# Optimization experiments

Hardware: AMD Instinct MI355X
Metric: run time of the kernel (lower is better)

## Reference

```python
"""Hybrid streaming encoder: one inference step of DEPTH layers for two request groups sharing weights.

Each layer (single mixer sub-layer, parallel branches, Griffin-style gated merge):
  xn = RMSNorm(h);  [u_a,g_a | q_b,k_b,v_b,g_b | f_c,q_c,i_c,g_c | m_a,m_b,m_c] = xn @ w_in
  A: multi-scale trailing mean pooling (windows 2/4/8/16 on 4 channel groups) minus token,
     per-group linear map, per-channel scale
  B: stick-breaking attention (QK-norm, no softmax, no positions, strictly causal)
  C: HGRN2 gated linear recurrence with state expansion (chunkwise, exact per-token)
  y_b = mixer_b * silu(g_b);  h <- h + (sum_b sigmoid(m_b) * (y_b @ w_branch[b])) @ w_out
16 learned meta tokens are prepended to the prompt streams and dropped from y_prompt.

Inputs:
  x_prompt (BATCH, SEQ, D_MODEL), x_sample (DEC_BATCH, DEC_SEQ, D_MODEL)
  cache_k, cache_v (DEPTH, DEC_BATCH, PAST_LEN, SB_HEADS, SB_HEAD_DIM)   post-QK-norm keys, values
  state_pool (DEPTH, DEC_BATCH, POOL_MAX-1, MIX_WIDTH)                  last 15 pooling-branch input rows
  state_hgrn (DEPTH, DEC_BATCH, HG_HEADS, HG_DK, HG_DV)                 HGRN2 matrix state
Returns the tuple:
  y_prompt (BATCH, SEQ, D_MODEL), y_sample (DEC_BATCH, DEC_SEQ, D_MODEL),
  k_prompt, v_prompt (DEPTH, BATCH, N_META+SEQ, SB_HEADS, SB_HEAD_DIM),
  pool_prompt (DEPTH, BATCH, POOL_MAX-1, MIX_WIDTH), hgrn_prompt (DEPTH, BATCH, HG_HEADS, HG_DK, HG_DV),
  k_sample, v_sample (DEPTH, DEC_BATCH, DEC_SEQ, SB_HEADS, SB_HEAD_DIM),
  pool_sample (DEPTH, DEC_BATCH, POOL_MAX-1, MIX_WIDTH), hgrn_sample (DEPTH, DEC_BATCH, HG_HEADS, HG_DK, HG_DV)
"""
import jax
import jax.numpy as jnp
from jax import lax

D_MODEL = 1024
BATCH = 8
SEQ = 2048
DEPTH = 2
DEC_BATCH = 32
DEC_SEQ = 64
PAST_LEN = 2048

CHUNK = 64
N_META = 16
MIX_WIDTH = 1024
POOL_WINDOWS = (2, 4, 8, 16)
POOL_GROUPS = len(POOL_WINDOWS)
POOL_GROUP_WIDTH = MIX_WIDTH // POOL_GROUPS
POOL_MAX = max(POOL_WINDOWS)
SB_HEADS = 8
SB_HEAD_DIM = MIX_WIDTH // SB_HEADS
SB_SCALE = SB_HEAD_DIM ** -0.5
QBLK = 128
HG_HEADS = 8
HG_DK = 128
HG_DV = MIX_WIDTH // HG_HEADS
N_BRANCH = 3
N_SPLIT = 13
EPS = 1e-6
LB_FLOOR = 1e-30


def rms_norm(x, g):
    xf = x.astype(jnp.float32)
    y = xf * lax.rsqrt(jnp.mean(xf * xf, axis=-1, keepdims=True) + EPS)
    return (y * g.astype(jnp.float32)).astype(x.dtype)


def pool_mixer(u, prefix, pos0, w_group, scale):
    '''u (B,L,W); prefix (B,POOL_MAX-1,W) = preceding rows (zeros at stream start).
    Trailing mean over w frames (count = frames available), minus the token itself.'''
    b, l, _ = u.shape
    p = POOL_MAX - 1
    full = jnp.concatenate([prefix.astype(u.dtype), u], axis=1)
    csum = jnp.pad(jnp.cumsum(full.astype(jnp.float32), axis=1), ((0, 0), (1, 0), (0, 0)))
    pos = (pos0 + jnp.arange(l)).astype(jnp.float32)
    hi = csum[:, p + 1:p + 1 + l]
    means = []
    for gi, w in enumerate(POOL_WINDOWS):
        sl = slice(gi * POOL_GROUP_WIDTH, (gi + 1) * POOL_GROUP_WIDTH)
        lo = csum[:, p + 1 - w:p + 1 - w + l, sl]
        cnt = jnp.minimum(pos + 1.0, float(w))
        means.append((hi[..., sl] - lo) / cnt[None, :, None])
    pooled = jnp.stack(means, axis=2)
    diff = pooled - u.astype(jnp.float32).reshape(b, l, POOL_GROUPS, POOL_GROUP_WIDTH)
    y = jnp.einsum('blgc,gce->blge', diff.astype(u.dtype), w_group).reshape(b, l, MIX_WIDTH)
    return y * scale, full[:, -p:]


def stick_breaking(q, k, v, q_pos0):
    '''q (B,Lq,H,d); k,v (B,Lk,H,d). Key positions 0..Lk-1, query positions q_pos0+i.
    A[t,s] = sigmoid(z_ts) * prod_{s<j<t} (1 - sigmoid(z_tj)), s < t.'''
    b, lq, h, d = q.shape
    lk = k.shape[1]
    qb = min(QBLK, lq)
    nblk = -(-lq // qb)
    qp = jnp.pad(q, ((0, 0), (0, nblk * qb - lq), (0, 0), (0, 0)))
    qblocks = qp.reshape(b, nblk, qb, h, d).transpose(1, 0, 2, 3, 4)
    kpos = jnp.arange(lk)

    def block(args):
        qblk, start = args
        z = jnp.einsum('bqhd,bkhd->bhqk', qblk, k).astype(jnp.float32) * SB_SCALE
        qpos = q_pos0 + start + jnp.arange(qb)
        mask = kpos[None, :] < qpos[:, None]
        log_keep = jnp.where(mask, jax.nn.log_sigmoid(-z), 0.0)
        later = lax.cumsum(log_keep, axis=3, reverse=True) - log_keep
        wts = jnp.where(mask, jnp.exp(jax.nn.log_sigmoid(z) + later), 0.0)
        return jnp.einsum('bhqk,bkhd->bqhd', wts.astype(v.dtype), v)

    out = lax.map(block, (qblocks, jnp.arange(nblk) * qb))
    return out.transpose(1, 0, 2, 3, 4).reshape(b, nblk * qb, h, d)[:, :lq]


def hgrn2(q, log_f, k, v, state0):
    '''q, log_f, k (B,L,H,DK); v (B,L,H,DV); state0 (B,H,DK,DV).
    S_t = diag(f_t) S_{t-1} + k_t v_t^T, o_t = S_t^T q_t, exact per token, blocks of CHUNK.'''
    b, l, h, _ = q.shape
    c = min(CHUNK, l)
    n = -(-l // c)
    pad = n * c - l
    def blocks(a):
        a = jnp.pad(a.astype(jnp.float32), ((0, 0), (0, pad), (0, 0), (0, 0)))
        return a.reshape(b, n, c, h, a.shape[-1]).transpose(1, 0, 3, 2, 4)
    causal = jnp.tril(jnp.ones((c, c), dtype=bool))[:, :, None]

    def step(s_prev, inp):
        qc, gc, kc, vc = inp
        cum = jnp.cumsum(gc, axis=2)
        o_inter = jnp.einsum('bhtk,bhkv->bhtv', qc * jnp.exp(cum), s_prev)
        gap = cum[:, :, :, None, :] - cum[:, :, None, :, :]
        decay = jnp.where(causal, jnp.exp(jnp.where(causal, gap, 0.0)), 0.0)
        att = jnp.einsum('bhtk,bhsk,bhtsk->bhts', qc, kc, decay)
        o = o_inter + jnp.einsum('bhts,bhsv->bhtv', att, vc)
        last = cum[:, :, -1:, :]
        s_new = jnp.exp(last[:, :, 0, :])[..., None] * s_prev + jnp.einsum('bhsk,bhsv->bhkv', kc * jnp.exp(last - cum), vc)
        return s_new, o

    s_fin, o = lax.scan(step, state0.astype(jnp.float32), (blocks(q), blocks(log_f), blocks(k), blocks(v)))
    o = o.transpose(1, 0, 3, 2, 4).reshape(b, n * c, h, -1)[:, :l]
    return o, s_fin


def mixer_layer(h, pos0, pool_prefix, k_past, v_past, hg_state, lb,
                norm_g, w_in, q_norm_g, k_norm_g, w_pool, pool_scale, hg_norm_g, w_branch, w_out):
    b, l, _ = h.shape
    xn = rms_norm(h, norm_g)
    (u_a, g_a, q_b, k_b, v_b, g_b, f_c, q_c, i_c, g_c,
     m_a, m_b, m_c) = jnp.split(xn @ w_in, N_SPLIT, axis=-1)
    heads = lambda t, d: t.reshape(b, l, -1, d)

    y_a, new_prefix = pool_mixer(u_a, pool_prefix, pos0, w_pool, pool_scale)
    y_a = y_a * jax.nn.silu(g_a)

    q = rms_norm(heads(q_b, SB_HEAD_DIM), q_norm_g)
    k = rms_norm(heads(k_b, SB_HEAD_DIM), k_norm_g)
    v = heads(v_b, SB_HEAD_DIM)
    if k_past is None:
        k_all, v_all, q_pos0 = k, v, 0
    else:
        k_all = jnp.concatenate([k_past.astype(k.dtype), k], axis=1)
        v_all = jnp.concatenate([v_past.astype(v.dtype), v], axis=1)
        q_pos0 = k_past.shape[1]
    y_b = stick_breaking(q, k_all, v_all, q_pos0).reshape(b, l, MIX_WIDTH) * jax.nn.silu(g_b)

    z = heads(f_c, HG_DK).astype(jnp.float32)
    lbh = lb.reshape(HG_HEADS, HG_DK).astype(jnp.float32)
    log_f = jnp.logaddexp(jnp.log(jnp.maximum(lbh, LB_FLOOR)), jnp.log1p(-lbh) + jax.nn.log_sigmoid(z))
    k_c = (1.0 - lbh) * jax.nn.sigmoid(-z)
    o_c, new_state = hgrn2(jax.nn.silu(heads(q_c, HG_DK)), log_f, k_c, heads(i_c, HG_DV), hg_state)
    o_c = rms_norm(o_c, hg_norm_g).astype(h.dtype).reshape(b, l, MIX_WIDTH)
    y_c = o_c * jax.nn.silu(g_c)

    ys = jnp.stack([y_a, y_b, y_c], axis=2)
    gates = jax.nn.sigmoid(jnp.stack([m_a, m_b, m_c], axis=2))
    merged = jnp.sum(gates * jnp.einsum('blnw,nwd->blnd', ys, w_branch), axis=2)
    h = h + merged @ w_out
    return h, k, v, new_prefix, new_state


def setup_inputs(seed: int = 0) -> dict:
    key = jax.random.key(seed)
    ks = jax.random.split(key, 17)
    nrm = lambda kk, shape, s: jax.random.normal(kk, shape, jnp.float32) * s
    return {
        'x_prompt': nrm(ks[0], (BATCH, SEQ, D_MODEL), 1.0),
        'x_sample': nrm(ks[1], (DEC_BATCH, DEC_SEQ, D_MODEL), 1.0),
        'cache_k': nrm(ks[2], (DEPTH, DEC_BATCH, PAST_LEN, SB_HEADS, SB_HEAD_DIM), 1.0),
        'cache_v': nrm(ks[3], (DEPTH, DEC_BATCH, PAST_LEN, SB_HEADS, SB_HEAD_DIM), 0.5),
        'state_pool': nrm(ks[4], (DEPTH, DEC_BATCH, POOL_MAX - 1, MIX_WIDTH), 1.0),
        'state_hgrn': nrm(ks[5], (DEPTH, DEC_BATCH, HG_HEADS, HG_DK, HG_DV), 0.5),
        'meta_tokens': nrm(ks[6], (N_META, D_MODEL), 1.0),
        'norm_g': 1.0 + nrm(ks[7], (DEPTH, D_MODEL), 0.05),
        'w_in': nrm(ks[8], (DEPTH, D_MODEL, N_SPLIT * MIX_WIDTH), D_MODEL ** -0.5),
        'q_norm_g': 1.0 + nrm(ks[9], (DEPTH, SB_HEAD_DIM), 0.05),
        'k_norm_g': 1.0 + nrm(ks[10], (DEPTH, SB_HEAD_DIM), 0.05),
        'w_pool': nrm(ks[11], (DEPTH, POOL_GROUPS, POOL_GROUP_WIDTH, POOL_GROUP_WIDTH), POOL_GROUP_WIDTH ** -0.5),
        'pool_scale': 1.0 + nrm(ks[12], (DEPTH, MIX_WIDTH), 0.05),
        'hgrn_lower_bounds': nrm(ks[13], (DEPTH, HG_HEADS * HG_DK), 0.1),
        'hgrn_norm_g': 1.0 + nrm(ks[14], (DEPTH, HG_DV), 0.05),
        'w_branch': nrm(ks[15], (DEPTH, N_BRANCH, MIX_WIDTH, D_MODEL), MIX_WIDTH ** -0.5),
        'w_out': nrm(ks[16], (DEPTH, D_MODEL, D_MODEL), D_MODEL ** -0.5),
    }


def reference(x_prompt, x_sample, cache_k, cache_v, state_pool, state_hgrn, meta_tokens,
              norm_g, w_in, q_norm_g, k_norm_g, w_pool, pool_scale, hgrn_lower_bounds,
              hgrn_norm_g, w_branch, w_out):
    lb_soft = jax.nn.softmax(hgrn_lower_bounds.astype(jnp.float32), axis=0)
    lower_bounds = jnp.cumsum(lb_soft, axis=0) - lb_soft[0:1]

    bp = x_prompt.shape[0]
    meta = jnp.broadcast_to(meta_tokens.astype(x_prompt.dtype)[None], (bp, N_META, D_MODEL))
    hp = jnp.concatenate([meta, x_prompt], axis=1)
    hs = x_sample
    past = cache_k.shape[2]
    kp, vp, pp, sp, ksm, vsm, psm, ssm = [], [], [], [], [], [], [], []
    for l in range(DEPTH):
        wl = (norm_g[l], w_in[l], q_norm_g[l], k_norm_g[l], w_pool[l], pool_scale[l],
              hgrn_norm_g[l], w_branch[l], w_out[l])
        hp, k_, v_, p_, s_ = mixer_layer(
            hp, 0, jnp.zeros((bp, POOL_MAX - 1, MIX_WIDTH), hp.dtype), None, None,
            jnp.zeros((bp, HG_HEADS, HG_DK, HG_DV), jnp.float32), lower_bounds[l], *wl)
        kp.append(k_); vp.append(v_); pp.append(p_); sp.append(s_.astype(hp.dtype))
        hs, k_, v_, p_, s_ = mixer_layer(
            hs, past, state_pool[l], cache_k[l], cache_v[l], state_hgrn[l], lower_bounds[l], *wl)
        ksm.append(k_); vsm.append(v_); psm.append(p_); ssm.append(s_.astype(state_hgrn.dtype))
    y_prompt = hp[:, N_META:]
    return (y_prompt, hs, jnp.stack(kp), jnp.stack(vp), jnp.stack(pp), jnp.stack(sp),
            jnp.stack(ksm), jnp.stack(vsm), jnp.stack(psm), jnp.stack(ssm))
```

## Files before the change

kernel.hip:

```cpp
#define MK_LAUNCHES 1
#include <hip/hip_runtime.h>
#include <cstdio>
#include <cstdint>
constexpr int D = 1024, BATCH = 8, SEQ = 2048, DEPTH = 2, DBATCH = 32, DSEQ = 64, PAST = 2048, NMETA = 16;
constexpr int LP = NMETA + SEQ;
constexpr int MP = BATCH * LP;
constexpr int MPAD = 16640;
constexpr int MS = DBATCH * DSEQ;
constexpr int MTOT = MPAD + MS;
constexpr int NPROJ = 13 * 1024;
constexpr float EPS = 1e-6f, LB_FLOOR = 1e-30f, SB_SCALE = 0.08838834764831845f;
constexpr size_t O_YP = 0, O_YS = 16777216, O_KP = 18874368, O_VP = 52690944, O_PP = 86507520, O_HP = 86753280,
                 O_KS = 88850432, O_VS = 93044736, O_PS = 97239040, O_HS = 98222080, O_END = 106610688;
#define GAS __attribute__((address_space(1)))
#define LAS __attribute__((address_space(3)))
typedef unsigned short bf16;
typedef unsigned v4u __attribute__((ext_vector_type(4)));
typedef unsigned v2u __attribute__((ext_vector_type(2)));
typedef float f32x4 __attribute__((ext_vector_type(4)));
typedef float f32x2 __attribute__((ext_vector_type(2)));
typedef float f32x16 __attribute__((ext_vector_type(16)));
typedef short bf16x8 __attribute__((ext_vector_type(8)));
typedef short bf16x4 __attribute__((ext_vector_type(4)));
#define LDS_WAIT() asm volatile("s_waitcnt lgkmcnt(0)" ::: "memory")
// ... 309 lines not shown
    }
    PG8_WAIT_V(0);
    PG8_BAR;
#undef PG8_SA
#undef PG8_SB
#undef PG8_STAGE
#undef PG8_LDA
#undef PG8_LDB
#undef PG8_MMA
#undef PG8_WAIT_V
#undef PG8_WAIT_L
#undef PG8_BAR
#undef PG8_SCHED
}

#define EPI_FOR_ROWS for (int ai = 0; ai < 2; ++ai) _Pragma("unroll") for (int m = 0; m < 4; ++m)
__device__ __forceinline__ v4u pack8(const f32x4 a, const f32x4 b) { v4u w; w.x = cvt_pk_bf16(a[0], a[1]); w.y = cvt_pk_bf16(a[2], a[3]); w.z = cvt_pk_bf16(b[0], b[1]); w.w = cvt_pk_bf16(b[2], b[3]); return w; }

#define NT_ST(p, v) __builtin_nontemporal_store((v), (p))
struct EpiProj {
    int layer; GAS unsigned char* ws; GAS float* out; const GAS float* qng; const GAS float* kng; const GAS float* lb;
    __device__ __forceinline__ void operator()(Acc& acc, const Unit& u, int wr, int wc, int fr, int fq, LAS unsigned char* lds) const {
        const int grp = u.pn >> 2, ct = u.pn & 3;
        const int row0 = u.pm * BM + wr * 64 + fr;
        const int cg0 = ct * 256 + wc * 32 + 8 * fq;
        const bool sample = u.pm >= MPAD / 256;
        if (grp == 2 || grp == 3) {
            LAS float* X = (LAS float*)(lds + LDS_XCH);
#pragma unroll
            EPI_FOR_ROWS {
// ... 15 lines not shown
                    const f32x4 a = acc[ai][bj][m][0] * rs * g0, b = acc[ai][bj][m][1] * rs * g1; const int col = cg0 + bj * 128;
                    if (grp == 2) NT_ST((GAS v4u*)(qdst + (size_t)row * 1024 + col), pack8(a, b));
                    else if (sample || row < MP) { GAS float* d = kdst + (size_t)row * 1024 + col; NT_ST((GAS f32x4*)d, a); NT_ST((GAS f32x4*)(d + 4), b); } } }
            return;
        }
        if (grp == 4) {
            GAS float* vdst = sample ? out + O_VS + (size_t)layer * MS * 1024 - (size_t)MPAD * 1024 : out + O_VP + (size_t)layer * MP * 1024;
#pragma unroll
            EPI_FOR_ROWS { const int row = row0 + ai * 128 + m * 16;
                if (sample || row < MP) {
#pragma unroll
                    for (int bj = 0; bj < 2; ++bj) { GAS float* d = vdst + (size_t)row * 1024 + cg0 + bj * 128; NT_ST((GAS f32x4*)d, acc[ai][bj][m][0]); NT_ST((GAS f32x4*)(d + 4), acc[ai][bj][m][1]); } } }
            return;
        }
        if (grp == 6) {
            GAS float* lf = (GAS float*)(ws + WS_LOGF); GAS bf16* kc = (GAS bf16*)(ws + WS_KC);
#pragma unroll
            for (int bj = 0; bj < 2; ++bj) { const int col = cg0 + bj * 128; const f32x4 l0 = *(const GAS f32x4*)(lb + col), l1 = *(const GAS f32x4*)(lb + col + 4);
#pragma unroll
                EPI_FOR_ROWS { const int row = row0 + ai * 128 + m * 16; f32x4 z[2] = {acc[ai][bj][m][0], acc[ai][bj][m][1]}; f32x4 lo[2], ko[2];
#pragma unroll
                    for (int n = 0; n < 2; ++n)
#pragma unroll
                        for (int j = 0; j < 4; ++j) { const float zz = z[n][j], l = n ? l1[j] : l0[j], e = fexp2(-fabsf(zz) * LOG2E), r = frcp(1.0f + e), er = e * r;
                            const float sp = zz >= 0.f ? r : er, sn = zz >= 0.f ? er : r, oml = 1.0f - l;
                            lo[n][j] = flog2(l + oml * sp); ko[n][j] = oml * sn; }
                    GAS float* d = lf + (size_t)row * 1024 + col; NT_ST((GAS f32x4*)d, lo[0]); NT_ST((GAS f32x4*)(d + 4), lo[1]);
                    NT_ST((GAS v4u*)(kc + (size_t)row * 1024 + col), pack8(ko[0], ko[1])); } }
            return;
        }
        size_t off; int act;
        switch (grp) {
            case 0: off = WS_UA; act = 0; break;   case 1: off = WS_SGA; act = 1; break;  case 5: off = WS_SGB; act = 1; break;
            case 7: off = WS_QC; act = 1; break;   case 8: off = WS_IC; act = 0; break;   case 9: off = WS_SGC; act = 1; break;
            default: off = WS_GATE + (size_t)(grp - 10) * RB16; act = 2; break;
        }
        GAS bf16* dst = (GAS bf16*)(ws + off);
#pragma unroll
        EPI_FOR_ROWS { const int row = row0 + ai * 128 + m * 16;
#pragma unroll
            for (int bj = 0; bj < 2; ++bj) { f32x4 a = acc[ai][bj][m][0], b = acc[ai][bj][m][1];
                if (act) {
// ... 99 lines not shown
        }
    }
};
}
__device__ __forceinline__ f32x16 mfma32(bf16x8 a, bf16x8 b, f32x16 c) { return __builtin_amdgcn_mfma_f32_32x32x16_bf16(a, b, c, 0, 0, 0); }
__device__ __forceinline__ f32x16 zero16() { f32x16 z;
#pragma unroll
    for (int i = 0; i < 16; ++i) z[i] = 0.f; return z; }
__device__ __forceinline__ bf16x8 cvt8(const f32x4 a, const f32x4 b) { const v4u w = pg8::pack8(a, b); return __builtin_bit_cast(bf16x8, w); }

namespace hg {
constexpr int P136 = 136, P72 = 72;
constexpr int L_QS = 0, L_QT = L_QS + 64 * P136 * 2, L_KT = L_QT + 64 * P136 * 2, L_KTT = L_KT + 64 * P136 * 2, L_VT = L_KTT + 128 * P72 * 2,
              L_ATT = L_VT + 128 * P72 * 2, L_ST = L_ATT + 64 * P72 * 2, L_SEG = L_ST + 128 * P136 * 2, L_EV = L_SEG + 8 * 128 * 4, L_PART = L_EV + 2 * 128 * 4, L_GN = L_PART + 64 * 4 * 4, L_END = L_GN + 128 * 4;
static_assert(L_END <= LDS_MISC, "hgrn LDS");
struct Pre { f32x2 lf[8]; unsigned q[8], k[8], v[8]; v2u sg[4]; };
#define HG_BAR() do { asm volatile("s_waitcnt lgkmcnt(0)" ::: "memory"); __builtin_amdgcn_s_barrier(); asm volatile("" ::: "memory"); } while (0)

template <int PART>
__device__ __forceinline__ void prefetch(Pre& P, const GAS unsigned char* ws, size_t row0, int nvalid, int seg, int colb  , int trow  , int sgcol  ) {
    const GAS float* LF = (const GAS float*)(ws + WS_LOGF) + row0 * 1024; const GAS bf16* QC = (const GAS bf16*)(ws + WS_QC) + row0 * 1024; const GAS bf16* KC = (const GAS bf16*)(ws + WS_KC) + row0 * 1024; const GAS bf16* IC = (const GAS bf16*)(ws + WS_IC) + row0 * 1024;
    if (PART & 2) { const GAS bf16* SGC = (const GAS bf16*)(ws + WS_SGC) + row0 * 1024; const unsigned so = (unsigned)((trow < nvalid ? trow : 0) * 1024 + sgcol);
#pragma unroll
      for (int g = 0; g < 4; ++g) P.sg[g] = *(const GAS v2u*)(SGC + so + 8 * g); }
    if (nvalid == 64) {
#pragma unroll
        for (int i = 0; i < 8; ++i) { const unsigned o = (unsigned)((seg * 8 + i) * 1024 + colb);
            if (PART & 1) P.lf[i] = *(const GAS f32x2*)(LF + o);
            if (PART & 2) { P.q[i] = *(const GAS unsigned*)(QC + o); P.k[i] = *(const GAS unsigned*)(KC + o); P.v[i] = *(const GAS unsigned*)(IC + o); } }
    } else {
#pragma unroll
        for (int i = 0; i < 8; ++i) { const int t = seg * 8 + i; const unsigned o = (unsigned)(t * 1024 + colb);
            if (t < nvalid) { if (PART & 1) P.lf[i] = *(const GAS f32x2*)(LF + o); if (PART & 2) { P.q[i] = *(const GAS unsigned*)(QC + o); P.k[i] = *(const GAS unsigned*)(KC + o); P.v[i] = *(const GAS unsigned*)(IC + o); } }
            else { if (PART & 1) P.lf[i] = (f32x2){0.f, 0.f}; if (PART & 2) { P.q[i] = 0u; P.k[i] = 0u; P.v[i] = 0u; } } }
    }
}

__device__ __forceinline__ void chain(Frame& F, int layer, bool sample, int b, int h) {
    LAS unsigned char* lds = F.lds; int tid = F.tid_(); asm volatile("" : "+v"(tid));
    const int lane = tid & 63, wave = F.wave, seg = wave; int kp = tid & 63, l31 = lane & 31, hh = lane >> 5;
    const int L = sample ? DSEQ : LP, nchunks = (L + 63) / 64;
    const size_t rowbase = sample ? (size_t)MPAD + (size_t)b * DSEQ : (size_t)b * LP;
    const int colb = h * 128 + 2 * kp;
    GAS bf16* YC = (GAS bf16*)(F.wsp() + WS_Y) + (size_t)2 * MTOT * 1024;
    const int kb = wave >> 1, vb0 = 2 * (wave & 1);
    f32x16 S[2];
    if (sample) { const GAS float* s0 = F_state_hgrn + (((size_t)layer * DBATCH + b) * 8 + h) * 16384;
#pragma unroll
        for (int vbi = 0; vbi < 2; ++vbi)
// ... 1 lines not shown
            for (int r = 0; r < 16; ++r) S[vbi][r] = s0[(size_t)(32 * kb + (r & 3) + 8 * (r >> 2) + 4 * hh) * 128 + 32 * (vb0 + vbi) + l31]; }
    else { S[0] = zero16(); S[1] = zero16(); }
#pragma unroll
    for (int vbi = 0; vbi < 2; ++vbi)
#pragma unroll
        for (int g = 0; g < 4; ++g) { v2u w; w.x = cvt_pk_bf16(S[vbi][4 * g], S[vbi][4 * g + 1]); w.y = cvt_pk_bf16(S[vbi][4 * g + 2], S[vbi][4 * g + 3]);
            *(LAS v2u*)(lds + L_ST + ((32 * (vb0 + vbi) + l31) * P136 + 32 * kb + 8 * g + 4 * hh) * 2) = w; }
    const int ovb = wave & 3, otb = wave >> 2;
    if (tid < 128) *(LAS float*)(lds + L_GN + tid * 4) = F_hng[layer * 128 + tid];
    Pre P; prefetch<3>(P, F.wsp(), rowbase, min(64, L), seg, colb, 32 * otb + l31, h * 128 + 32 * ovb + 4 * hh);
    for (int c = 0; c < nchunks; ++c) {
        asm volatile("" : "+v"(l31), "+v"(hh), "+v"(kp));
        const int nvalid = min(64, L - 64 * c); const size_t row0 = rowbase + (size_t)64 * c;
        float c0[8], c1[8]; { float a0 = 0.f, a1 = 0.f;
#pragma unroll
            for (int i = 0; i < 8; ++i) { a0 += P.lf[i].x; a1 += P.lf[i].y; c0[i] = a0; c1[i] = a1; }
            *(LAS f32x2*)(lds + L_SEG + (seg * 128 + 2 * kp) * 4) = (f32x2){a0, a1}; }
        if (c + 1 < nchunks) prefetch<1>(P, F.wsp(), rowbase + (size_t)64 * (c + 1), min(64, L - 64 * (c + 1)), seg, colb, 32 * otb + l31, h * 128 + 32 * ovb + 4 * hh);
        HG_BAR();
        float off0 = 0.f, off1 = 0.f, m0 = 0.f, m1 = 0.f, la0 = 0.f, la1 = 0.f;
#pragma unroll
        for (int s = 0; s < 8; ++s) { const f32x2 tt = *(const LAS f32x2*)(lds + L_SEG + (s * 128 + 2 * kp) * 4);
            if (s < seg) { off0 += tt.x; off1 += tt.y; } if (s < 4) { m0 += tt.x; m1 += tt.y; } la0 += tt.x; la1 += tt.y; }
        unsigned ktt0[8], ktt1[8], vt0[8], vt1[8]; const float e2m0 = fexp2(m0), e2m1 = fexp2(m1);
#pragma unroll
        for (int i = 0; i < 8; ++i) { const int t = seg * 8 + i; const float cu0 = off0 + c0[i], cu1 = off1 + c1[i];
            const float q0 = bf_lo(P.q[i]), q1 = bf_hi(P.q[i]), k0 = bf_lo(P.k[i]), k1 = bf_hi(P.k[i]);
            const float em0 = fexp2(cu0 - m0), em1 = fexp2(cu1 - m1), ek0 = fexp2(m0 - cu0), ek1 = fexp2(m1 - cu1), eq0 = em0 * e2m0, eq1 = em1 * e2m1;
            *(LAS unsigned*)(lds + L_QS + (t * P136 + 2 * kp) * 2) = cvt_pk_bf16(q0 * eq0, q1 * eq1);
            *(LAS unsigned*)(lds + L_QT + (t * P136 + 2 * kp) * 2) = cvt_pk_bf16(q0 * em0, q1 * em1);
            const unsigned kt = cvt_pk_bf16(k0 * ek0, k1 * ek1);
// ... 60 lines not shown
    for (int vbi = 0; vbi < 2; ++vbi)
#pragma unroll
        for (int r = 0; r < 16; ++r) sf[(size_t)(32 * kb + (r & 3) + 8 * (r >> 2) + 4 * hh) * 128 + 32 * (vb0 + vbi) + l31] = S[vbi][r];
    HG_BAR();
}
}

namespace sb {
constexpr float R_STOP = -136.0f;
constexpr int KROW = 272, SLOT = 32 * KROW + 128 * 64;
static_assert(8 * SLOT + 64 <= LDS_MISC, "attention LDS");
constexpr int L_DONE = 8 * SLOT;
struct Grp { const GAS float* k_old; const GAS float* v_old; const GAS float* k_new; const GAS float* v_new; };

struct TileRegs { f32x4 k0, k1, v0, v1; };
__device__ __forceinline__ void tile_issue(TileRegs& t, const Grp& g, int kt, int past, int L, int c, int rp) {
    const int s0 = 32 * kt; const bool old = s0 < past; const int rl = old ? 31 : (L - 1 - (s0 - past));
    const GAS float* kb = old ? g.k_old + (size_t)s0 * 1024 : g.k_new + (size_t)(s0 - past) * 1024; const GAS float* vb = old ? g.v_old + (size_t)s0 * 1024 : g.v_new + (size_t)(s0 - past) * 1024;
    if (rl >= 31) {
        const unsigned o = (unsigned)(2 * rp * 1024 + 4 * c);
        t.k0 = *(const GAS f32x4*)(kb + o); t.k1 = *(const GAS f32x4*)(kb + o + 1024); t.v0 = *(const GAS f32x4*)(vb + o); t.v1 = *(const GAS f32x4*)(vb + o + 1024);
        return; }
    const int r0 = min(2 * rp, rl), r1 = min(2 * rp + 1, rl);
    t.k0 = *(const GAS f32x4*)(kb + (size_t)r0 * 1024 + 4 * c); t.k1 = *(const GAS f32x4*)(kb + (size_t)r1 * 1024 + 4 * c);
    t.v0 = *(const GAS f32x4*)(vb + (size_t)r0 * 1024 + 4 * c); t.v1 = *(const GAS f32x4*)(vb + (size_t)r1 * 1024 + 4 * c);
}
__device__ __forceinline__ void tile_commit(const TileRegs& t, LAS unsigned char* slot, int c, int rp) {
    v2u a; a.x = cvt_pk_bf16(t.k0[0], t.k0[1]); a.y = cvt_pk_bf16(t.k0[2], t.k0[3]); *(LAS v2u*)(slot + (2 * rp) * KROW + 8 * c) = a;
    a.x = cvt_pk_bf16(t.k1[0], t.k1[1]); a.y = cvt_pk_bf16(t.k1[2], t.k1[3]); *(LAS v2u*)(slot + (2 * rp + 1) * KROW + 8 * c) = a;
    LAS unsigned char* vt = slot + 32 * KROW; const int r7 = rp & 7, f = 2 * (rp >> 3) + ((r7 >> 1) & 1);
    const int u = ((f ^ (c & 3)) * 16) + (r7 >> 2) * 8 + (rp & 1) * 4;
#pragma unroll
    for (int j = 0; j < 4; ++j) *(LAS unsigned*)(vt + (4 * c + j) * 64 + u) = cvt_pk_bf16(t.v0[j], t.v1[j]);
}

template <int NG>
__device__ __forceinline__ void block_unit(Frame& F, int layer, int unit  ) {
    constexpr int W = 8 / NG;
    int tid = F.tid_(); asm volatile("" : "+v"(tid)); const int lane = tid & 63, wave = F.wave, l31 = lane & 31, hh = lane >> 5;
    LAS unsigned char* lds = F.lds;
    const bool sample = NG > 1; const int L = sample ? DSEQ : LP, past = sample ? PAST : 0, nqt = (L + 31) / 32;
    const int gi = wave / W, wi = wave - gi * W;
    int bh, qt0; if (!sample) { const int jj = unit >> 6; bh = unit & 63; const int j = jj < 6 ? 7 - jj : jj == 6 ? 8 : 8 - jj; qt0 = 8 * j; } else { bh = unit * NG + gi; qt0 = 0; }
    const int b = bh >> 3, h = bh & 7; const int qt = qt0 + wi; const bool wave_on = qt < nqt;
    const size_t rowbase = sample ? (size_t)MPAD + (size_t)b * DSEQ : (size_t)b * LP;
    Grp g;
    g.k_new = (sample ? F.outp() + O_KS + (size_t)layer * MS * 1024 + (size_t)b * DSEQ * 1024 : F.outp() + O_KP + (size_t)layer * MP * 1024 + (size_t)b * LP * 1024) + h * 128;
    g.v_new = (sample ? F.outp() + O_VS + (size_t)layer * MS * 1024 + (size_t)b * DSEQ * 1024 : F.outp() + O_VP + (size_t)layer * MP * 1024 + (size_t)b * LP * 1024) + h * 128;
    g.k_old = F_cache_k + ((size_t)layer * DBATCH + b) * PAST * 1024 + h * 128; g.v_old = F_cache_v + ((size_t)layer * DBATCH + b) * PAST * 1024 + h * 128;
    const int dt0 = (past >> 5) + qt0;
    const int tq = 32 * qt + l31; const bool qvalid = wave_on && tq < L; const size_t qrow = rowbase + (tq < L ? tq : L - 1);
    const GAS bf16* Q = (const GAS bf16*)(F.wsp() + WS_Q) + qrow * 1024 + h * 128 + 8 * hh;
    bf16x8 qf[8];
#pragma unroll
    for (int st = 0; st < 8; ++st) qf[st] = *(const GAS bf16x8*)(Q + 16 * st);
    f32x16 O[4] = {zero16(), zero16(), zero16(), zero16()};
    const int qpos = past + tq; float R = 0.f; bool done = !wave_on;
    const int sc = tid & 31, srp = NG == 1 ? (tid >> 5) : ((tid & (64 * W - 1)) >> 5);
    if (NG == 1) { for (int j0 = 0; j0 < W; j0 += 4) { TileRegs t[4];
#pragma unroll
            for (int j = 0; j < 4; ++j) tile_issue(t[j], g, dt0 + j0 + j, past, L, sc, srp);
#pragma unroll
            for (int j = 0; j < 4; ++j) tile_commit(t[j], lds + ((dt0 + j0 + j) & (W - 1)) * SLOT, sc, srp); } }
    else { for (int j = 0; j < W; ++j) { TileRegs t[4];
#pragma unroll
            for (int ps = 0; ps < 4; ++ps) tile_issue(t[ps], g, dt0 + j, past, L, sc, srp + 4 * ps);
#pragma unroll
            for (int ps = 0; ps < 4; ++ps) tile_commit(t[ps], lds + (gi * W + ((dt0 + j) & (W - 1))) * SLOT, sc, srp + 4 * ps); } }
    if (lane == 0) *(LAS unsigned*)(lds + L_DONE + 4 * wave) = done ? 1u : 0u;
    HG_BAR();
    for (int i = 0; ; ++i) {
        const int kt = dt0 + wi - i;
        const int knew = dt0 - i - 1;
        TileRegs pre; if (NG == 1 && knew >= 0) tile_issue(pre, g, knew, past, L, sc, srp);
        if (!done && kt >= 0) {
            const LAS unsigned char* slot = lds + (gi * W + (kt & (W - 1))) * SLOT; const int s0 = 32 * kt;
            f32x16 sa = zero16();
#pragma unroll
            for (int st = 0; st < 8; ++st) sa = mfma32(*(const LAS bf16x8*)(slot + l31 * KROW + (16 * st + 8 * hh) * 2), qf[st], sa);
            const bool diag = i == 0;
            float sg[16], kp[16];
#pragma unroll
            for (int r = 0; r < 16; ++r) { const float e = fexp2(-sa[r]), rc = frcp(1.0f + e); sg[r] = rc; kp[r] = e * rc; }
            if (diag) {
#pragma unroll
                for (int r = 0; r < 16; ++r) { const int key = s0 + (r & 3) + 8 * (r >> 2) + 4 * hh; const bool ok = key < qpos; kp[r] = ok ? kp[r] : 1.0f; sg[r] = ok ? sg[r] : 0.f; } }
            float ex[16], T[4], Tp[4];
#pragma unroll
            for (int gq = 0; gq < 4; ++gq) { ex[4 * gq + 3] = 1.0f; ex[4 * gq + 2] = kp[4 * gq + 3]; ex[4 * gq + 1] = ex[4 * gq + 2] * kp[4 * gq + 2]; ex[4 * gq] = ex[4 * gq + 1] * kp[4 * gq + 1]; T[gq] = ex[4 * gq] * kp[4 * gq]; Tp[gq] = __shfl_xor(T[gq], 32); }
            float carry[4]; { float above = fexp2(R);
#pragma unroll
                for (int gq = 3; gq >= 0; --gq) { carry[gq] = above * (hh == 0 ? Tp[gq] : 1.0f); above *= T[gq] * Tp[gq]; }
                R += flog2(fmaxf(((T[0] * Tp[0]) * (T[1] * Tp[1])) * ((T[2] * Tp[2]) * (T[3] * Tp[3])), 1e-45f)); }
            float w[16];
#pragma unroll
            for (int r = 0; r < 16; ++r) w[r] = sg[r] * (carry[r >> 2] * ex[r]);
            const LAS unsigned char* vt = slot + 32 * KROW;
#pragma unroll
            for (int s = 0; s < 2; ++s) { v4u pw; pw.x = cvt_pk_bf16(w[8 * s], w[8 * s + 1]); pw.y = cvt_pk_bf16(w[8 * s + 2], w[8 * s + 3]); pw.z = cvt_pk_bf16(w[8 * s + 4], w[8 * s + 5]); pw.w = cvt_pk_bf16(w[8 * s + 6], w[8 * s + 7]);
                const bf16x8 pb = __builtin_bit_cast(bf16x8, pw);
#pragma unroll
                for (int db = 0; db < 4; ++db) { const int d = 32 * db + l31;
                    O[db] = mfma32(*(const LAS bf16x8*)(vt + d * 64 + (((2 * s + hh) ^ ((d >> 2) & 3)) * 16)), pb, O[db]); } }
            if (kt == 0 || __all(R < R_STOP)) { done = true; if (lane == 0) *(LAS unsigned*)(lds + L_DONE + 4 * wave) = 1u; }
        } else if (!done && kt < 0) { done = true; if (lane == 0) *(LAS unsigned*)(lds + L_DONE + 4 * wave) = 1u; }
        HG_BAR();
        const v4u d0 = *(const LAS v4u*)(lds + L_DONE), d1 = *(const LAS v4u*)(lds + L_DONE + 16);
        if ((d0.x & d0.y & d0.z & d0.w & d1.x & d1.y & d1.z & d1.w) != 0u) break;
        if (NG == 1) { if (knew >= 0) tile_commit(pre, lds + (knew & (W - 1)) * SLOT, sc, srp); }
        else if (knew >= 0) { TileRegs t[4];
#pragma unroll
            for (int ps = 0; ps < 4; ++ps) tile_issue(t[ps], g, knew, past, L, sc, srp + 4 * ps);
#pragma unroll
            for (int ps = 0; ps < 4; ++ps) tile_commit(t[ps], lds + (gi * W + (knew & (W - 1))) * SLOT, sc, srp + 4 * ps); }
        HG_BAR();
    }
    if (qvalid) { const GAS bf16* SG = (const GAS bf16*)(F.wsp() + WS_SGB) + qrow * 1024 + h * 128 + 4 * hh; GAS bf16* Y = (GAS bf16*)(F.wsp() + WS_Y) + (size_t)MTOT * 1024 + qrow * 1024 + h * 128 + 4 * hh;
        v2u sgv[4][4];
#pragma unroll
        for (int db = 0; db < 4; ++db)
#pragma unroll
            for (int gq = 0; gq < 4; ++gq) sgv[db][gq] = *(const GAS v2u*)(SG + 32 * db + 8 * gq);
#pragma unroll
        for (int db = 0; db < 4; ++db)
#pragma unroll
            for (int gq = 0; gq < 4; ++gq) { const v2u s = sgv[db][gq]; v2u o;
                o.x = cvt_pk_bf16(O[db][4 * gq] * bf_lo(s.x), O[db][4 * gq + 1] * bf_hi(s.x)); o.y = cvt_pk_bf16(O[db][4 * gq + 2] * bf_lo(s.y), O[db][4 * gq + 3] * bf_hi(s.y));
// ... 17 lines not shown
    const size_t rowbase = sample ? (size_t)MPAD + (size_t)b * DSEQ : (size_t)b * LP;
    const GAS bf16* UA = (const GAS bf16*)(F.wsp() + WS_UA);
    { v4u sv[9];
#pragma unroll
      for (int q = 0; q < 9; ++q) { const int idx = tid + 512 * q, i = idx >> 5, ch = idx & 31, t = t0 - 15 + i; v4u v = {0u, 0u, 0u, 0u};
        if (idx < 143 * 32) { if (t >= 0 && t < L) v = *(const GAS v4u*)(UA + (rowbase + t) * 1024 + 256 * g + 8 * ch);
            else if (t < 0 && sample) { const GAS float* sp = F_state_pool + (((size_t)layer * DBATCH + b) * 15 + (15 + t)) * 1024 + 256 * g + 8 * ch; v = pg8::pack8(*(const GAS f32x4*)sp, *(const GAS f32x4*)(sp + 4)); } }
        sv[q] = v; }
#pragma unroll
      for (int q = 0; q < 9; ++q) { const int idx = tid + 512 * q, i = idx >> 5, ch = idx & 31; if (idx < 143 * 32) *(LAS v4u*)(lds + L_UT + i * RS + ch * 16) = sv[q]; } }
    const GAS bf16* WT = (const GAS bf16*)(F.wsp() + WS_WPOOL) + ((size_t)layer * 4 + g) * 65536 + (size_t)(32 * wave + l31) * 256 + 8 * hh;
    bf16x8 wf[16];
#pragma unroll
    for (int st = 0; st < 16; ++st) wf[st] = *(const GAS bf16x8*)(WT + 16 * st);
    const GAS float* sc = F_pool_scale + layer * 1024 + 256 * g + 32 * wave + 4 * hh; const GAS bf16* SGA = (const GAS bf16*)(F.wsp() + WS_SGA); GAS bf16* YA = (GAS bf16*)(F.wsp() + WS_Y);
    v2u sgv[4][4]; f32x4 scv[4];
#pragma unroll
    for (int rb = 0; rb < 4; ++rb) { const int r = 32 * rb + l31; const size_t ro = (rowbase + t0 + (r < nrows ? r : 0)) * 1024 + 256 * g + 32 * wave + 4 * hh;
#pragma unroll
        for (int gg = 0; gg < 4; ++gg) sgv[rb][gg] = __builtin_nontemporal_load((const GAS v2u*)(SGA + ro + 8 * gg)); }
#pragma unroll
    for (int gg = 0; gg < 4; ++gg) scv[gg] = *(const GAS f32x4*)(sc + 8 * gg);
    HG_BAR();
    { const int ch = tid & 31, rs = tid >> 5, r0 = 8 * rs; float sum[8];
#pragma unroll
      for (int j = 0; j < 8; ++j) sum[j] = 0.f;
      for (int j = 1; j < w; ++j) { const v4u v = *(const LAS v4u*)(lds + L_UT + (15 + r0 - j) * RS + ch * 16);
          sum[0] += bf_lo(v.x); sum[1] += bf_hi(v.x); sum[2] += bf_lo(v.y); sum[3] += bf_hi(v.y); sum[4] += bf_lo(v.z); sum[5] += bf_hi(v.z); sum[6] += bf_lo(v.w); sum[7] += bf_hi(v.w); }
#pragma unroll
      for (int i = 0; i < 8; ++i) { const int r = r0 + i; const v4u v = *(const LAS v4u*)(lds + L_UT + (15 + r) * RS + ch * 16);
          float x[8] = {bf_lo(v.x), bf_hi(v.x), bf_lo(v.y), bf_hi(v.y), bf_lo(v.z), bf_hi(v.z), bf_lo(v.w), bf_hi(v.w)};
          const float rc = sample ? 1.0f / (float)w : 1.0f / fminf((float)(t0 + r) + 1.0f, (float)w); float d[8];
#pragma unroll
          for (int j = 0; j < 8; ++j) { sum[j] += x[j]; d[j] = sum[j] * rc - x[j]; }
          *(LAS v4u*)(lds + L_DF + r * RS + ch * 16) = pg8::pack8((f32x4){d[0], d[1], d[2], d[3]}, (f32x4){d[4], d[5], d[6], d[7]});
          const v4u o = *(const LAS v4u*)(lds + L_UT + (15 + r - (w - 1)) * RS + ch * 16);
          sum[0] -= bf_lo(o.x); sum[1] -= bf_hi(o.x); sum[2] -= bf_lo(o.y); sum[3] -= bf_hi(o.y); sum[4] -= bf_lo(o.z); sum[5] -= bf_hi(o.z); sum[6] -= bf_lo(o.w); sum[7] -= bf_hi(o.w); } }
    HG_BAR();
    f32x16 acc[4] = {zero16(), zero16(), zero16(), zero16()};
#pragma unroll
    for (int st = 0; st < 16; ++st) { const bf16x8 a = wf[st];
#pragma unroll
        for (int rb = 0; rb < 4; ++rb) { const bf16x8 bb = *(const LAS bf16x8*)(lds + L_DF + (32 * rb + l31) * RS + (16 * st + 8 * hh) * 2); acc[rb] = mfma32(a, bb, acc[rb]); } }
#pragma unroll
    for (int rb = 0; rb < 4; ++rb) { const int r = 32 * rb + l31; const size_t ro = (rowbase + t0 + (r < nrows ? r : 0)) * 1024 + 256 * g + 32 * wave + 4 * hh;
        if (r < nrows) {
#pragma unroll
            for (int gg = 0; gg < 4; ++gg) { const v2u s = sgv[rb][gg]; v2u o;
                o.x = cvt_pk_bf16(acc[rb][4 * gg] * scv[gg][0] * bf_lo(s.x), acc[rb][4 * gg + 1] * scv[gg][1] * bf_hi(s.x)); o.y = cvt_pk_bf16(acc[rb][4 * gg + 2] * scv[gg][2] * bf_lo(s.y), acc[rb][4 * gg + 3] * scv[gg][3] * bf_hi(s.y));
                *(GAS v2u*)(YA + ro + 8 * gg) = o; } } }
    HG_BAR();
}
}

#ifndef MERGE_TAIL
#define MERGE_TAIL 6
#endif
#ifndef WGM_PROJ
#define WGM_PROJ 4
#endif
#ifndef WGM_SQ
#define WGM_SQ 1
#endif
constexpr int U_HG_P = BATCH * 8, U_HG_S = DBATCH * 8;
constexpr int U0_HGS = U_HG_P, U0_ATT = U0_HGS + U_HG_S, U0_POOL = U0_ATT + sb::NUNITS, U_TOTAL = U0_POOL + pl::NUNITS;
// ... 129 lines not shown
```

Baseline: 1.922 ms.

## Store HGRN log-forget in fp16, shift attention tiles, restage pool output via LDS

Three changes are bundled. The HGRN log-forget workspace is now written and read as fp16 instead of fp32, halving that traffic at some cost in precision. The prompt stick-breaking attention shifts query and key tiles by the 16 meta tokens, with new unit-to-tile scheduling, boundary masking and one-tile-deeper prefetch of key and value tiles. The pool mixer epilogue now stages results through LDS so that gate loads and output stores become coalesced 16-byte row accesses, at the cost of extra barriers and LDS traffic.

```diff
diff --git a/kernel.hip b/kernel.hip
--- a/kernel.hip
+++ b/kernel.hip
@@ -347,6 +347,9 @@
 #undef PG8_SCHED
 }
 
+typedef _Float16 h16x2 __attribute__((ext_vector_type(2)));
+__device__ __forceinline__ unsigned cvt_pk_f16(float a, float b) { const f32x2 t = {a, b}; return __builtin_bit_cast(unsigned, __builtin_convertvector(t, h16x2)); }
+__device__ __forceinline__ v4u pack8h(const f32x4 a, const f32x4 b) { v4u w; w.x = cvt_pk_f16(a[0], a[1]); w.y = cvt_pk_f16(a[2], a[3]); w.z = cvt_pk_f16(b[0], b[1]); w.w = cvt_pk_f16(b[2], b[3]); return w; }
 #define EPI_FOR_ROWS for (int ai = 0; ai < 2; ++ai) _Pragma("unroll") for (int m = 0; m < 4; ++m)
 __device__ __forceinline__ v4u pack8(const f32x4 a, const f32x4 b) { v4u w; w.x = cvt_pk_bf16(a[0], a[1]); w.y = cvt_pk_bf16(a[2], a[3]); w.z = cvt_pk_bf16(b[0], b[1]); w.w = cvt_pk_bf16(b[2], b[3]); return w; }
 
@@ -392,7 +395,7 @@
             return;
         }
         if (grp == 6) {
-            GAS float* lf = (GAS float*)(ws + WS_LOGF); GAS bf16* kc = (GAS bf16*)(ws + WS_KC);
+            GAS _Float16* lf = (GAS _Float16*)(ws + WS_LOGF); GAS bf16* kc = (GAS bf16*)(ws + WS_KC);
 #pragma unroll
             for (int bj = 0; bj < 2; ++bj) { const int col = cg0 + bj * 128; const f32x4 l0 = *(const GAS f32x4*)(lb + col), l1 = *(const GAS f32x4*)(lb + col + 4);
 #pragma unroll
@@ -403,7 +406,7 @@
                         for (int j = 0; j < 4; ++j) { const float zz = z[n][j], l = n ? l1[j] : l0[j], e = fexp2(-fabsf(zz) * LOG2E), r = frcp(1.0f + e), er = e * r;
                             const float sp = zz >= 0.f ? r : er, sn = zz >= 0.f ? er : r, oml = 1.0f - l;
                             lo[n][j] = flog2(l + oml * sp); ko[n][j] = oml * sn; }
-                    GAS float* d = lf + (size_t)row * 1024 + col; NT_ST((GAS f32x4*)d, lo[0]); NT_ST((GAS f32x4*)(d + 4), lo[1]);
+                    NT_ST((GAS v4u*)(lf + (size_t)row * 1024 + col), pack8h(lo[0], lo[1]));
                     NT_ST((GAS v4u*)(kc + (size_t)row * 1024 + col), pack8(ko[0], ko[1])); } }
             return;
         }
@@ -533,25 +536,25 @@
 constexpr int L_QS = 0, L_QT = L_QS + 64 * P136 * 2, L_KT = L_QT + 64 * P136 * 2, L_KTT = L_KT + 64 * P136 * 2, L_VT = L_KTT + 128 * P72 * 2,
               L_ATT = L_VT + 128 * P72 * 2, L_ST = L_ATT + 64 * P72 * 2, L_SEG = L_ST + 128 * P136 * 2, L_EV = L_SEG + 8 * 128 * 4, L_PART = L_EV + 2 * 128 * 4, L_GN = L_PART + 64 * 4 * 4, L_END = L_GN + 128 * 4;
 static_assert(L_END <= LDS_MISC, "hgrn LDS");
-struct Pre { f32x2 lf[8]; unsigned q[8], k[8], v[8]; v2u sg[4]; };
+struct Pre { unsigned lf[8]; unsigned q[8], k[8], v[8]; v2u sg[4]; };
 #define HG_BAR() do { asm volatile("s_waitcnt lgkmcnt(0)" ::: "memory"); __builtin_amdgcn_s_barrier(); asm volatile("" ::: "memory"); } while (0)
 
 template <int PART>
 __device__ __forceinline__ void prefetch(Pre& P, const GAS unsigned char* ws, size_t row0, int nvalid, int seg, int colb  , int trow  , int sgcol  ) {
-    const GAS float* LF = (const GAS float*)(ws + WS_LOGF) + row0 * 1024; const GAS bf16* QC = (const GAS bf16*)(ws + WS_QC) + row0 * 1024; const GAS bf16* KC = (const GAS bf16*)(ws + WS_KC) + row0 * 1024; const GAS bf16* IC = (const GAS bf16*)(ws + WS_IC) + row0 * 1024;
+    const GAS _Float16* LF = (const GAS _Float16*)(ws + WS_LOGF) + row0 * 1024; const GAS bf16* QC = (const GAS bf16*)(ws + WS_QC) + row0 * 1024; const GAS bf16* KC = (const GAS bf16*)(ws + WS_KC) + row0 * 1024; const GAS bf16* IC = (const GAS bf16*)(ws + WS_IC) + row0 * 1024;
     if (PART & 2) { const GAS bf16* SGC = (const GAS bf16*)(ws + WS_SGC) + row0 * 1024; const unsigned so = (unsigned)((trow < nvalid ? trow : 0) * 1024 + sgcol);
 #pragma unroll
       for (int g = 0; g < 4; ++g) P.sg[g] = *(const GAS v2u*)(SGC + so + 8 * g); }
     if (nvalid == 64) {
 #pragma unroll
         for (int i = 0; i < 8; ++i) { const unsigned o = (unsigned)((seg * 8 + i) * 1024 + colb);
-            if (PART & 1) P.lf[i] = *(const GAS f32x2*)(LF + o);
+            if (PART & 1) P.lf[i] = *(const GAS unsigned*)(LF + o);
             if (PART & 2) { P.q[i] = *(const GAS unsigned*)(QC + o); P.k[i] = *(const GAS unsigned*)(KC + o); P.v[i] = *(const GAS unsigned*)(IC + o); } }
     } else {
 #pragma unroll
         for (int i = 0; i < 8; ++i) { const int t = seg * 8 + i; const unsigned o = (unsigned)(t * 1024 + colb);
-            if (t < nvalid) { if (PART & 1) P.lf[i] = *(const GAS f32x2*)(LF + o); if (PART & 2) { P.q[i] = *(const GAS unsigned*)(QC + o); P.k[i] = *(const GAS unsigned*)(KC + o); P.v[i] = *(const GAS unsigned*)(IC + o); } }
-            else { if (PART & 1) P.lf[i] = (f32x2){0.f, 0.f}; if (PART & 2) { P.q[i] = 0u; P.k[i] = 0u; P.v[i] = 0u; } } }
+            if (t < nvalid) { if (PART & 1) P.lf[i] = *(const GAS unsigned*)(LF + o); if (PART & 2) { P.q[i] = *(const GAS unsigned*)(QC + o); P.k[i] = *(const GAS unsigned*)(KC + o); P.v[i] = *(const GAS unsigned*)(IC + o); } }
+            else { if (PART & 1) P.lf[i] = 0u; if (PART & 2) { P.q[i] = 0u; P.k[i] = 0u; P.v[i] = 0u; } } }
     }
 }
 
@@ -583,7 +586,7 @@
         const int nvalid = min(64, L - 64 * c); const size_t row0 = rowbase + (size_t)64 * c;
         float c0[8], c1[8]; { float a0 = 0.f, a1 = 0.f;
 #pragma unroll
-            for (int i = 0; i < 8; ++i) { a0 += P.lf[i].x; a1 += P.lf[i].y; c0[i] = a0; c1[i] = a1; }
+            for (int i = 0; i < 8; ++i) { const pg8::h16x2 hv = __builtin_bit_cast(pg8::h16x2, P.lf[i]); a0 += (float)hv.x; a1 += (float)hv.y; c0[i] = a0; c1[i] = a1; }
             *(LAS f32x2*)(lds + L_SEG + (seg * 128 + 2 * kp) * 4) = (f32x2){a0, a1}; }
         if (c + 1 < nchunks) prefetch<1>(P, F.wsp(), rowbase + (size_t)64 * (c + 1), min(64, L - 64 * (c + 1)), seg, colb, 32 * otb + l31, h * 128 + 32 * ovb + 4 * hh);
         HG_BAR();
@@ -674,16 +677,16 @@
 struct Grp { const GAS float* k_old; const GAS float* v_old; const GAS float* k_new; const GAS float* v_new; };
 
 struct TileRegs { f32x4 k0, k1, v0, v1; };
-__device__ __forceinline__ void tile_issue(TileRegs& t, const Grp& g, int kt, int past, int L, int c, int rp) {
-    const int s0 = 32 * kt; const bool old = s0 < past; const int rl = old ? 31 : (L - 1 - (s0 - past));
-    const GAS float* kb = old ? g.k_old + (size_t)s0 * 1024 : g.k_new + (size_t)(s0 - past) * 1024; const GAS float* vb = old ? g.v_old + (size_t)s0 * 1024 : g.v_new + (size_t)(s0 - past) * 1024;
-    if (rl >= 31) {
+__device__ __forceinline__ void tile_issue(TileRegs& t, const Grp& g, int kt, int past, int L, int c, int rp, int sh) {
+    const int s0 = 32 * kt - sh; const bool old = s0 + sh < past; const int rl = old ? 31 : (L - 1 - (s0 - past)), lo = s0 < 0 ? -s0 : 0;
+    const GAS float* kb = old ? g.k_old + (ptrdiff_t)s0 * 1024 : g.k_new + (ptrdiff_t)(s0 - past) * 1024; const GAS float* vb = old ? g.v_old + (ptrdiff_t)s0 * 1024 : g.v_new + (ptrdiff_t)(s0 - past) * 1024;
+    if (rl >= 31 && lo == 0) {
         const unsigned o = (unsigned)(2 * rp * 1024 + 4 * c);
         t.k0 = *(const GAS f32x4*)(kb + o); t.k1 = *(const GAS f32x4*)(kb + o + 1024); t.v0 = *(const GAS f32x4*)(vb + o); t.v1 = *(const GAS f32x4*)(vb + o + 1024);
         return; }
-    const int r0 = min(2 * rp, rl), r1 = min(2 * rp + 1, rl);
-    t.k0 = *(const GAS f32x4*)(kb + (size_t)r0 * 1024 + 4 * c); t.k1 = *(const GAS f32x4*)(kb + (size_t)r1 * 1024 + 4 * c);
-    t.v0 = *(const GAS f32x4*)(vb + (size_t)r0 * 1024 + 4 * c); t.v1 = *(const GAS f32x4*)(vb + (size_t)r1 * 1024 + 4 * c);
+    const int r0 = max(min(2 * rp, rl), lo), r1 = max(min(2 * rp + 1, rl), lo);
+    t.k0 = *(const GAS f32x4*)(kb + (ptrdiff_t)r0 * 1024 + 4 * c); t.k1 = *(const GAS f32x4*)(kb + (ptrdiff_t)r1 * 1024 + 4 * c);
+    t.v0 = *(const GAS f32x4*)(vb + (ptrdiff_t)r0 * 1024 + 4 * c); t.v1 = *(const GAS f32x4*)(vb + (ptrdiff_t)r1 * 1024 + 4 * c);
 }
 __device__ __forceinline__ void tile_commit(const TileRegs& t, LAS unsigned char* slot, int c, int rp) {
     v2u a; a.x = cvt_pk_bf16(t.k0[0], t.k0[1]); a.y = cvt_pk_bf16(t.k0[2], t.k0[3]); *(LAS v2u*)(slot + (2 * rp) * KROW + 8 * c) = a;
@@ -699,17 +702,17 @@
     constexpr int W = 8 / NG;
     int tid = F.tid_(); asm volatile("" : "+v"(tid)); const int lane = tid & 63, wave = F.wave, l31 = lane & 31, hh = lane >> 5;
     LAS unsigned char* lds = F.lds;
-    const bool sample = NG > 1; const int L = sample ? DSEQ : LP, past = sample ? PAST : 0, nqt = (L + 31) / 32;
+    const bool sample = NG > 1; constexpr int sh = NG == 1 ? 16 : 0; const int L = sample ? DSEQ : LP, past = sample ? PAST : 0, nqt = (L + sh + 31) / 32;
     const int gi = wave / W, wi = wave - gi * W;
-    int bh, qt0; if (!sample) { const int jj = unit >> 6; bh = unit & 63; const int j = jj < 6 ? 7 - jj : jj == 6 ? 8 : 8 - jj; qt0 = 8 * j; } else { bh = unit * NG + gi; qt0 = 0; }
-    const int b = bh >> 3, h = bh & 7; const int qt = qt0 + wi; const bool wave_on = qt < nqt;
+    int bh, qt0; bool wave_on; if (!sample) { const int j = 8 - (unit >> 6); bh = unit & 63; qt0 = j == 0 ? 0 : 8 * j - 7; wave_on = j > 0 || wi == 0; } else { bh = unit * NG + gi; qt0 = 0; wave_on = wi < nqt; }
+    const int b = bh >> 3, h = bh & 7; const int qt = qt0 + wi;
     const size_t rowbase = sample ? (size_t)MPAD + (size_t)b * DSEQ : (size_t)b * LP;
     Grp g;
     g.k_new = (sample ? F.outp() + O_KS + (size_t)layer * MS * 1024 + (size_t)b * DSEQ * 1024 : F.outp() + O_KP + (size_t)layer * MP * 1024 + (size_t)b * LP * 1024) + h * 128;
     g.v_new = (sample ? F.outp() + O_VS + (size_t)layer * MS * 1024 + (size_t)b * DSEQ * 1024 : F.outp() + O_VP + (size_t)layer * MP * 1024 + (size_t)b * LP * 1024) + h * 128;
     g.k_old = F_cache_k + ((size_t)layer * DBATCH + b) * PAST * 1024 + h * 128; g.v_old = F_cache_v + ((size_t)layer * DBATCH + b) * PAST * 1024 + h * 128;
     const int dt0 = (past >> 5) + qt0;
-    const int tq = 32 * qt + l31; const bool qvalid = wave_on && tq < L; const size_t qrow = rowbase + (tq < L ? tq : L - 1);
+    const int tq = 32 * qt - sh + l31; const bool qvalid = wave_on && tq >= 0 && tq < L; const size_t qrow = rowbase + (tq < 0 ? 0 : tq < L ? tq : L - 1);
     const GAS bf16* Q = (const GAS bf16*)(F.wsp() + WS_Q) + qrow * 1024 + h * 128 + 8 * hh;
     bf16x8 qf[8];
 #pragma unroll
@@ -719,22 +722,23 @@
     const int sc = tid & 31, srp = NG == 1 ? (tid >> 5) : ((tid & (64 * W - 1)) >> 5);
     if (NG == 1) { for (int j0 = 0; j0 < W; j0 += 4) { TileRegs t[4];
 #pragma unroll
-            for (int j = 0; j < 4; ++j) tile_issue(t[j], g, dt0 + j0 + j, past, L, sc, srp);
+            for (int j = 0; j < 4; ++j) tile_issue(t[j], g, dt0 + j0 + j, past, L, sc, srp, sh);
 #pragma unroll
             for (int j = 0; j < 4; ++j) tile_commit(t[j], lds + ((dt0 + j0 + j) & (W - 1)) * SLOT, sc, srp); } }
     else { for (int j = 0; j < W; ++j) { TileRegs t[4];
 #pragma unroll
-            for (int ps = 0; ps < 4; ++ps) tile_issue(t[ps], g, dt0 + j, past, L, sc, srp + 4 * ps);
+            for (int ps = 0; ps < 4; ++ps) tile_issue(t[ps], g, dt0 + j, past, L, sc, srp + 4 * ps, sh);
 #pragma unroll
             for (int ps = 0; ps < 4; ++ps) tile_commit(t[ps], lds + (gi * W + ((dt0 + j) & (W - 1))) * SLOT, sc, srp + 4 * ps); } }
     if (lane == 0) *(LAS unsigned*)(lds + L_DONE + 4 * wave) = done ? 1u : 0u;
+    TileRegs pre; if (NG == 1 && dt0 - 1 >= 0) tile_issue(pre, g, dt0 - 1, past, L, sc, srp, sh);
     HG_BAR();
     for (int i = 0; ; ++i) {
         const int kt = dt0 + wi - i;
         const int knew = dt0 - i - 1;
-        TileRegs pre; if (NG == 1 && knew >= 0) tile_issue(pre, g, knew, past, L, sc, srp);
+        TileRegs pre2; if (NG == 1 && knew - 1 >= 0) tile_issue(pre2, g, knew - 1, past, L, sc, srp, sh);
         if (!done && kt >= 0) {
-            const LAS unsigned char* slot = lds + (gi * W + (kt & (W - 1))) * SLOT; const int s0 = 32 * kt;
+            const LAS unsigned char* slot = lds + (gi * W + (kt & (W - 1))) * SLOT; const int s0 = 32 * kt - sh;
             f32x16 sa = zero16();
 #pragma unroll
             for (int st = 0; st < 8; ++st) sa = mfma32(*(const LAS bf16x8*)(slot + l31 * KROW + (16 * st + 8 * hh) * 2), qf[st], sa);
@@ -742,9 +746,9 @@
             float sg[16], kp[16];
 #pragma unroll
             for (int r = 0; r < 16; ++r) { const float e = fexp2(-sa[r]), rc = frcp(1.0f + e); sg[r] = rc; kp[r] = e * rc; }
-            if (diag) {
-#pragma unroll
-                for (int r = 0; r < 16; ++r) { const int key = s0 + (r & 3) + 8 * (r >> 2) + 4 * hh; const bool ok = key < qpos; kp[r] = ok ? kp[r] : 1.0f; sg[r] = ok ? sg[r] : 0.f; } }
+            if (diag || (sh != 0 && kt == 0)) { const int khi = diag ? qpos : 0x7fffffff;
+#pragma unroll
+                for (int r = 0; r < 16; ++r) { const int key = s0 + (r & 3) + 8 * (r >> 2) + 4 * hh; const bool ok = key < khi && key >= 0; kp[r] = ok ? kp[r] : 1.0f; sg[r] = ok ? sg[r] : 0.f; } }
             float ex[16], T[4], Tp[4];
 #pragma unroll
             for (int gq = 0; gq < 4; ++gq) { ex[4 * gq + 3] = 1.0f; ex[4 * gq + 2] = kp[4 * gq + 3]; ex[4 * gq + 1] = ex[4 * gq + 2] * kp[4 * gq + 2]; ex[4 * gq] = ex[4 * gq + 1] * kp[4 * gq + 1]; T[gq] = ex[4 * gq] * kp[4 * gq]; Tp[gq] = __shfl_xor(T[gq], 32); }
@@ -767,10 +771,10 @@
         HG_BAR();
         const v4u d0 = *(const LAS v4u*)(lds + L_DONE), d1 = *(const LAS v4u*)(lds + L_DONE + 16);
         if ((d0.x & d0.y & d0.z & d0.w & d1.x & d1.y & d1.z & d1.w) != 0u) break;
-        if (NG == 1) { if (knew >= 0) tile_commit(pre, lds + (knew & (W - 1)) * SLOT, sc, srp); }
+        if (NG == 1) { if (knew >= 0) tile_commit(pre, lds + (knew & (W - 1)) * SLOT, sc, srp); pre = pre2; }
         else if (knew >= 0) { TileRegs t[4];
 #pragma unroll
-            for (int ps = 0; ps < 4; ++ps) tile_issue(t[ps], g, knew, past, L, sc, srp + 4 * ps);
+            for (int ps = 0; ps < 4; ++ps) tile_issue(t[ps], g, knew, past, L, sc, srp + 4 * ps, sh);
 #pragma unroll
             for (int ps = 0; ps < 4; ++ps) tile_commit(t[ps], lds + (gi * W + (knew & (W - 1))) * SLOT, sc, srp + 4 * ps); }
         HG_BAR();
@@ -818,11 +822,10 @@
 #pragma unroll
     for (int st = 0; st < 16; ++st) wf[st] = *(const GAS bf16x8*)(WT + 16 * st);
     const GAS float* sc = F_pool_scale + layer * 1024 + 256 * g + 32 * wave + 4 * hh; const GAS bf16* SGA = (const GAS bf16*)(F.wsp() + WS_SGA); GAS bf16* YA = (GAS bf16*)(F.wsp() + WS_Y);
-    v2u sgv[4][4]; f32x4 scv[4];
-#pragma unroll
-    for (int rb = 0; rb < 4; ++rb) { const int r = 32 * rb + l31; const size_t ro = (rowbase + t0 + (r < nrows ? r : 0)) * 1024 + 256 * g + 32 * wave + 4 * hh;
-#pragma unroll
-        for (int gg = 0; gg < 4; ++gg) sgv[rb][gg] = __builtin_nontemporal_load((const GAS v2u*)(SGA + ro + 8 * gg)); }
+    v4u sgq[8]; f32x4 scv[4];
+#pragma unroll
+    for (int q = 0; q < 8; ++q) { const int cq = tid + 512 * q, row = cq >> 5, ch8 = cq & 31;
+        sgq[q] = __builtin_nontemporal_load((const GAS v4u*)(SGA + (rowbase + t0 + (row < nrows ? row : 0)) * 1024 + 256 * g + 8 * ch8)); }
 #pragma unroll
     for (int gg = 0; gg < 4; ++gg) scv[gg] = *(const GAS f32x4*)(sc + 8 * gg);
     HG_BAR();
@@ -846,13 +849,20 @@
     for (int st = 0; st < 16; ++st) { const bf16x8 a = wf[st];
 #pragma unroll
         for (int rb = 0; rb < 4; ++rb) { const bf16x8 bb = *(const LAS bf16x8*)(lds + L_DF + (32 * rb + l31) * RS + (16 * st + 8 * hh) * 2); acc[rb] = mfma32(a, bb, acc[rb]); } }
-#pragma unroll
-    for (int rb = 0; rb < 4; ++rb) { const int r = 32 * rb + l31; const size_t ro = (rowbase + t0 + (r < nrows ? r : 0)) * 1024 + 256 * g + 32 * wave + 4 * hh;
-        if (r < nrows) {
-#pragma unroll
-            for (int gg = 0; gg < 4; ++gg) { const v2u s = sgv[rb][gg]; v2u o;
-                o.x = cvt_pk_bf16(acc[rb][4 * gg] * scv[gg][0] * bf_lo(s.x), acc[rb][4 * gg + 1] * scv[gg][1] * bf_hi(s.x)); o.y = cvt_pk_bf16(acc[rb][4 * gg + 2] * scv[gg][2] * bf_lo(s.y), acc[rb][4 * gg + 3] * scv[gg][3] * bf_hi(s.y));
-                *(GAS v2u*)(YA + ro + 8 * gg) = o; } } }
+    HG_BAR();
+    constexpr int TS = 1040;
+    static_assert(128 * TS <= L_END, "pool output image");
+#pragma unroll
+    for (int rb = 0; rb < 4; ++rb)
+#pragma unroll
+        for (int gg = 0; gg < 4; ++gg) { const f32x4 t = {acc[rb][4 * gg] * scv[gg][0], acc[rb][4 * gg + 1] * scv[gg][1], acc[rb][4 * gg + 2] * scv[gg][2], acc[rb][4 * gg + 3] * scv[gg][3]};
+            *(LAS f32x4*)(lds + (32 * rb + l31) * TS + (32 * wave + 8 * gg + 4 * hh) * 4) = t; }
+    HG_BAR();
+#pragma unroll
+    for (int q = 0; q < 8; ++q) { const int cq = tid + 512 * q, row = cq >> 5, ch8 = cq & 31;
+        if (row < nrows) { const f32x4 a = *(const LAS f32x4*)(lds + row * TS + ch8 * 32), b = *(const LAS f32x4*)(lds + row * TS + ch8 * 32 + 16); const v4u s = sgq[q];
+            const f32x4 ga = {bf_lo(s.x), bf_hi(s.x), bf_lo(s.y), bf_hi(s.y)}, gb = {bf_lo(s.z), bf_hi(s.z), bf_lo(s.w), bf_hi(s.w)};
+            *(GAS v4u*)(YA + (rowbase + t0 + row) * 1024 + 256 * g + 8 * ch8) = pg8::pack8(a * ga, b * gb); } }
     HG_BAR();
 }
 }
```

New measurement: 1.909 ms, median of 3. No clear change (-0.7%).
